# Optimization experiments

Hardware: AMD Instinct MI355X
Metric: run time of the kernel (lower is better)

## Reference

```python
import numpy as np
import jax, jax.numpy as jnp
from jax import lax

D_MODEL = 1024
BATCH = 2
SEQ = 8192
DEPTH = 2

GRID_W = 64
CTX_LEN = 256
M_HEADS = 4
M_DQK = 128
M_DV = 256
M_CHUNK = 64
M_QK = M_HEADS * M_DQK
M_V = M_HEADS * M_DV
M_GATES = 2 * 2 * M_HEADS
A_HEADS = 8
A_KV_HEADS = 2
A_GROUP = A_HEADS // A_KV_HEADS
A_HD = 128
A_Q = A_HEADS * A_HD
A_KV = A_KV_HEADS * A_HD
Q_BLOCK = 128
ROPE_THETA = 10000.0
C_WIDTH = D_MODEL
CONV_K = 3
D_FF = 4 * D_MODEL
N_MOD = 6
EPS = 1e-6
COL_SIZES = (M_QK, M_QK, M_V, M_V, M_GATES, A_Q, A_KV, A_KV, C_WIDTH, C_WIDTH, C_WIDTH, D_MODEL, D_MODEL, D_MODEL)
IN_COLS = sum(COL_SIZES)


def rms_norm(x, g):
    xf = x.astype(jnp.float32)
    y = xf * lax.rsqrt(jnp.mean(xf * xf, axis=-1, keepdims=True) + EPS)
    return (y * g).astype(x.dtype)


def modulate(x, shift, scale):
    return x * (1 + scale) + shift


def heads(t, n):
    return t.reshape(*t.shape[:-1], n, t.shape[-1] // n)


def split_columns(z):
    return jnp.split(z, np.cumsum(COL_SIZES)[:-1].tolist(), axis=-1)


def axial_rope_tables(n_tokens):
    rows = n_tokens // GRID_W
    row_idx = jnp.repeat(jnp.arange(rows), GRID_W)
    col_idx = jnp.tile(jnp.arange(GRID_W), rows)
    n_freq = A_HD // 4
    inv_freq = ROPE_THETA ** (-jnp.arange(n_freq, dtype=jnp.float32) / n_freq)
    pos = jnp.stack([row_idx, col_idx], axis=-1).astype(jnp.float32)
    ang = pos[:, :, None] * inv_freq
    return jnp.cos(ang), jnp.sin(ang)


def apply_rope(x, cos, sin):
    b, s, h, d = x.shape
    xr = x.astype(jnp.float32).reshape(b, s, h, 2, 2, d // 4)
    x1, x2 = xr[..., 0, :], xr[..., 1, :]
    cs = cos[None, :, None]
    sn = sin[None, :, None]
    out = jnp.stack([x1 * cs - x2 * sn, x1 * sn + x2 * cs], axis=-2)
    return out.reshape(b, s, h, d).astype(x.dtype)


def mlstm_scan(q, k, v, log_i, log_f, state):
    b, h, s, _ = q.shape
    dv = v.shape[-1]
    nc = s // M_CHUNK

    def chunks(t):
        return jnp.moveaxis(t.reshape(b, h, nc, M_CHUNK, *t.shape[3:]), 2, 0)

    tri = jnp.tril(jnp.ones((M_CHUNK, M_CHUNK), dtype=bool))

    def step(carry, inp):
        c_mat, n_vec, m = carry
        qc, kc, vc, ic, fc = inp
        bcum = jnp.cumsum(fc, axis=-1)
        d = jnp.where(tri, bcum[..., :, None] - bcum[..., None, :] + ic[..., None, :], -jnp.inf)
        inter = bcum + m[..., None]
        m_t = jnp.maximum(inter, jnp.max(d, axis=-1))
        w_intra = jnp.exp(d - m_t[..., None])
        w_inter = jnp.exp(inter - m_t)
        s_qk = jnp.einsum('bhtd,bhsd->bhts', qc, kc) * w_intra
        num = jnp.einsum('bhts,bhsv->bhtv', s_qk, vc) + w_inter[..., None] * jnp.einsum('bhtd,bhdv->bhtv', qc, c_mat)
        den = jnp.sum(s_qk, axis=-1) + w_inter * jnp.einsum('bhtd,bhd->bht', qc, n_vec)
        h_out = num / jnp.maximum(jnp.abs(den), jnp.exp(-m_t))[..., None]
        b_last = bcum[..., -1]
        g = b_last[..., None] - bcum + ic
        m_new = jnp.maximum(b_last + m, jnp.max(g, axis=-1))
        w_g = jnp.exp(g - m_new[..., None])
        w_c = jnp.exp(b_last + m - m_new)
        c_new = w_c[..., None, None] * c_mat + jnp.einsum('bhs,bhsd,bhsv->bhdv', w_g, kc, vc)
        n_new = w_c[..., None] * n_vec + jnp.einsum('bhs,bhsd->bhd', w_g, kc)
        return (c_new, n_new, m_new), h_out

    state, hs = lax.scan(step, state, (chunks(q), chunks(k), chunks(v), chunks(log_i), chunks(log_f)))
    return state, jnp.moveaxis(hs, 0, 2).reshape(b, h, s, dv)


def mlstm_inputs(parts, gate_b):
    mq, mk, mv, mg = parts[0], parts[1], parts[2], parts[4]
    bsz, n = mq.shape[:2]

    def hm(t):
        return jnp.swapaxes(heads(t, M_HEADS), 1, 2).astype(jnp.float32)

    gates = (mg.reshape(bsz, n, 2, 2, M_HEADS).astype(jnp.float32) + gate_b).transpose(0, 2, 3, 4, 1)
    return hm(mq) * (M_DQK ** -0.5), hm(mk), hm(mv), gates


def mlstm_bidirectional(q_l, k_l, v_l, g_l, q_c, k_c, v_c, g_c):
    bsz = q_l.shape[0]
    init = (jnp.zeros((bsz, M_HEADS, M_DQK, M_DV), jnp.float32),
            jnp.zeros((bsz, M_HEADS, M_DQK), jnp.float32),
            jnp.zeros((bsz, M_HEADS), jnp.float32))
    outs = []
    for direction in range(2):
        rev = (lambda t: jnp.flip(t, axis=2)) if direction == 1 else (lambda t: t)

        def run(q, k, v, g, state):
            return mlstm_scan(rev(q), rev(k), rev(v), rev(g[:, direction, 0]),
                              rev(jax.nn.log_sigmoid(g[:, direction, 1])), state)

        ctx_state, h_c = run(q_c, k_c, v_c, g_c, init)
        _, h_l = run(q_l, k_l, v_l, g_l, ctx_state)
        outs.append((rev(h_l), rev(h_c)))
    return outs[0][0] + outs[1][0], outs[0][1] + outs[1][1]


def mlstm_output(h, o_pre, gain):
    h = jnp.swapaxes(h, 1, 2)
    h = h * lax.rsqrt(jnp.mean(h * h, axis=-1, keepdims=True) + EPS)
    h = h.reshape(*h.shape[:2], M_V) * gain
    return (h * jax.nn.sigmoid(o_pre.astype(jnp.float32))).astype(o_pre.dtype)


def gqa_attend(q, k, v):
    s = jnp.einsum('bqhgd,bkhd->bhgqk', q, k).astype(jnp.float32) * (A_HD ** -0.5)
    p = jax.nn.softmax(s, axis=-1).astype(v.dtype)
    return jnp.einsum('bhgqk,bkhd->bqhgd', p, v)


def latent_attention(q, k_all, v_all):
    b, s = q.shape[:2]
    nb = s // Q_BLOCK
    qb = jnp.moveaxis(q.reshape(b, nb, Q_BLOCK, A_KV_HEADS, A_GROUP, A_HD), 1, 0)
    out = lax.map(lambda blk: gqa_attend(blk, k_all, v_all), qb)
    return jnp.moveaxis(out, 0, 1).reshape(b, s, A_Q)


def context_attention(q, k, v):
    b, n = q.shape[:2]
    return gqa_attend(q.reshape(b, n, A_KV_HEADS, A_GROUP, A_HD), k, v).reshape(b, n, A_Q)


def attn_q(parts, q_g):
    return rms_norm(heads(parts[5], A_HEADS), q_g)


def attn_kv(parts, k_g):
    return rms_norm(heads(parts[6], A_KV_HEADS), k_g), heads(parts[7], A_KV_HEADS)


def short_conv(u, w):
    up = jnp.pad(u, ((0, 0), (1, 1), (0, 0)))
    return w[0] * up[:, :-2] + w[1] * up[:, 1:-1] + w[2] * up[:, 2:]


def conv_branch(parts, w):
    u, gate_b, gate_c = parts[8], parts[9], parts[10]
    return gate_b * short_conv(gate_c * u, w)


def merge_branches(y_m, y_a, y_c, parts, w_pm, w_pa, w_pc, w_o):
    ga, gb, gc = parts[11], parts[12], parts[13]
    merged = (jax.nn.sigmoid(ga) * (y_m @ w_pm) + jax.nn.sigmoid(gb) * (y_a @ w_pa)
              + jax.nn.sigmoid(gc) * (y_c @ w_pc))
    return merged @ w_o


def squared_relu_mlp(h, w_up, w_down):
    return jnp.square(jax.nn.relu(h @ w_up)) @ w_down


def setup_inputs(seed: int = 0) -> dict:
    key = jax.random.key(seed)
    ks = jax.random.split(key, 24)
    nrm = jax.random.normal
    f32 = jnp.float32
    ib = 0.1 * nrm(ks[8], (DEPTH, 2, 1, M_HEADS), f32)
    fb = 3.0 + jnp.linspace(0.0, 3.0, M_HEADS, dtype=f32)[None, None, None, :] + 0.1 * nrm(ks[9], (DEPTH, 2, 1, M_HEADS), f32)
    return {
        'x': nrm(ks[0], (BATCH, SEQ, D_MODEL), f32),
        'c': nrm(ks[1], (BATCH, D_MODEL), f32),
        'ctx': nrm(ks[2], (BATCH, CTX_LEN, D_MODEL), f32),
        'c_ctx': nrm(ks[3], (D_MODEL,), f32),
        'w_ada': nrm(ks[4], (DEPTH, D_MODEL, N_MOD * D_MODEL), f32) * (0.5 * D_MODEL ** -0.5),
        'b_ada': 0.02 * nrm(ks[5], (DEPTH, N_MOD * D_MODEL), f32),
        'norm1': 1.0 + 0.05 * nrm(ks[6], (DEPTH, D_MODEL), f32),
        'norm2': 1.0 + 0.05 * nrm(ks[7], (DEPTH, D_MODEL), f32),
        'w_in': nrm(ks[10], (DEPTH, D_MODEL, IN_COLS), f32) * D_MODEL ** -0.5,
        'mlstm_gate_b': jnp.concatenate([ib, fb], axis=2),
        'mlstm_norm': 1.0 + 0.05 * nrm(ks[11], (DEPTH, M_V), f32),
        'q_norm': 1.0 + 0.05 * nrm(ks[12], (DEPTH, A_HD), f32),
        'k_norm': 1.0 + 0.05 * nrm(ks[13], (DEPTH, A_HD), f32),
        'conv_w': nrm(ks[14], (DEPTH, CONV_K, C_WIDTH), f32) * CONV_K ** -0.5,
        'w_proj_m': nrm(ks[15], (DEPTH, M_V, D_MODEL), f32) * M_V ** -0.5,
        'w_proj_a': nrm(ks[16], (DEPTH, A_Q, D_MODEL), f32) * A_Q ** -0.5,
        'w_proj_c': nrm(ks[17], (DEPTH, C_WIDTH, D_MODEL), f32) * C_WIDTH ** -0.5,
        'w_out': nrm(ks[18], (DEPTH, D_MODEL, D_MODEL), f32) * D_MODEL ** -0.5,
        'w_up': nrm(ks[19], (DEPTH, D_MODEL, D_FF), f32) * D_MODEL ** -0.5,
        'w_down': nrm(ks[20], (DEPTH, D_FF, D_MODEL), f32) * D_FF ** -0.5,
        'final_norm': 1.0 + 0.05 * nrm(ks[21], (D_MODEL,), f32),
    }


def reference(x, c, ctx, c_ctx, w_ada, b_ada, norm1, norm2, w_in, mlstm_gate_b, mlstm_norm, q_norm, k_norm,
              conv_w, w_proj_m, w_proj_a, w_proj_c, w_out, w_up, w_down, final_norm):
    cos, sin = axial_rope_tables(x.shape[1])
    for layer in range(DEPTH):
        need_ctx = layer < DEPTH - 1
        mod_l = jax.nn.silu(c) @ w_ada[layer] + b_ada[layer]
        mod_c = jax.nn.silu(c_ctx) @ w_ada[layer] + b_ada[layer]
        sh1, sc1, g1, sh2, sc2, g2 = jnp.split(mod_l[:, None, :], N_MOD, axis=-1)
        csh1, csc1, cg1, csh2, csc2, cg2 = jnp.split(mod_c, N_MOD, axis=-1)

        p_l = split_columns(modulate(rms_norm(x, norm1[layer]), sh1, sc1) @ w_in[layer])
        p_c = split_columns(modulate(rms_norm(ctx, norm1[layer]), csh1, csc1) @ w_in[layer])

        mq_l, mk_l, mv_l, mg_l = mlstm_inputs(p_l, mlstm_gate_b[layer])
        mq_c, mk_c, mv_c, mg_c = mlstm_inputs(p_c, mlstm_gate_b[layer])
        hm_l, hm_c = mlstm_bidirectional(mq_l, mk_l, mv_l, mg_l, mq_c, mk_c, mv_c, mg_c)
        ym_l = mlstm_output(hm_l, p_l[3], mlstm_norm[layer])

        aq_l = apply_rope(attn_q(p_l, q_norm[layer]), cos, sin)
        ak_l, av_l = attn_kv(p_l, k_norm[layer])
        ak_l = apply_rope(ak_l, cos, sin)
        ak_c, av_c = attn_kv(p_c, k_norm[layer])
        ya_l = latent_attention(aq_l, jnp.concatenate([ak_c, ak_l], axis=1), jnp.concatenate([av_c, av_l], axis=1))

        yc_l = conv_branch(p_l, conv_w[layer])

        x = x + g1 * merge_branches(ym_l, ya_l, yc_l, p_l, w_proj_m[layer], w_proj_a[layer], w_proj_c[layer], w_out[layer])
        x = x + g2 * squared_relu_mlp(modulate(rms_norm(x, norm2[layer]), sh2, sc2), w_up[layer], w_down[layer])

        if need_ctx:
            ym_c = mlstm_output(hm_c, p_c[3], mlstm_norm[layer])
            ya_c = context_attention(attn_q(p_c, q_norm[layer]), ak_c, av_c)
            yc_c = conv_branch(p_c, conv_w[layer])
            ctx = ctx + cg1 * merge_branches(ym_c, ya_c, yc_c, p_c, w_proj_m[layer], w_proj_a[layer], w_proj_c[layer], w_out[layer])
            ctx = ctx + cg2 * squared_relu_mlp(modulate(rms_norm(ctx, norm2[layer]), csh2, csc2), w_up[layer], w_down[layer])
    return rms_norm(x, final_norm)
```

## Files before the change

### kernel.hip

```cpp
#include <hip/hip_runtime.h>
#include <hip/hip_cooperative_groups.h>
#include <cstdio>
#include <cstdint>
namespace cg = cooperative_groups;

#ifndef MULTI_LAUNCH
#define MULTI_LAUNCH 0
#endif

typedef unsigned short bf16_t;
typedef short s16x8 __attribute__((ext_vector_type(8)));
typedef short s16x4 __attribute__((ext_vector_type(4)));
typedef float f32x4 __attribute__((ext_vector_type(4)));
typedef float f32x2 __attribute__((ext_vector_type(2)));
typedef unsigned u32x4 __attribute__((ext_vector_type(4)));
typedef unsigned u32x2 __attribute__((ext_vector_type(2)));

constexpr int D = 1024, TR = 16896, PB = 8448, NCTX = 256, SEQ = 8192, INC = 10768, DFF = 4096;
constexpr int NMT = TR / 128;
constexpr float EPS = 1e-6f;
constexpr float QSCALE = 0.08838834764831845f * 1.4426950408889634f;
constexpr float MQSCALE = 0.08838834764831845f;

constexpr size_t E1 = (size_t)TR * 1024 * 2;
// ... 221 lines not shown
    for (int i = 0; i < 4; ++i) { const int col = 256 * i + lane * 4; gv4[i] = *(const f32x4*)(gvec + col); sh4[i] = *(const f32x4*)(mod + col); sc4[i] = *(const f32x4*)(mod + 1024 + col); }
    float ss = 0.f;
#pragma unroll
    for (int i = 0; i < 4; ++i) ss += xv[i][0] * xv[i][0] + xv[i][1] * xv[i][1] + xv[i][2] * xv[i][2] + xv[i][3] * xv[i][3];
#pragma unroll
    for (int o = 32; o >= 1; o >>= 1) ss += shx(ss, o, lane);
    const float rstd = rsqrtf(ss * (1.f / 1024.f) + EPS);
#pragma unroll
    for (int i = 0; i < 4; ++i) {
#pragma unroll
      for (int e = 0; e < 4; ++e) xv[i][e] = (xv[i][e] * rstd * gv4[i][e]) * (1.f + sc4[i][e]) + sh4[i][e];
    }
#pragma unroll
    for (int i = 0; i < 4; ++i) {
      u32x2 o; o.x = pk2(xv[i][0], xv[i][1]); o.y = pk2(xv[i][2], xv[i][3]);
      *(u32x2*)(hout + (size_t)R * 1024 + 256 * i + lane * 4) = o;
    }
    if (which == 0) {
      float sj[16];
#pragma unroll
      for (int j = 0; j < 16; ++j) {
        float sacc = 0.f;
#pragma unroll
        for (int i = 0; i < 4; ++i) { const f32x4 wv = *(const f32x4*)(wgt + j * 1024 + 256 * i + lane * 4); sacc += xv[i][0] * wv[0] + xv[i][1] * wv[1] + xv[i][2] * wv[2] + xv[i][3] * wv[3]; }
        sj[j] = sacc;
      }
      const bool b5 = lane & 32, b4 = lane & 16, b3 = lane & 8, b2 = lane & 4;
      float a8[8], a4[4], a2[2];
#pragma unroll
      for (int j = 0; j < 8; ++j) { const float keep = b5 ? sj[8 + j] : sj[j], send = b5 ? sj[j] : sj[8 + j]; a8[j] = keep + shx(send, 32, lane); }
#pragma unroll
      for (int j = 0; j < 4; ++j) { const float keep = b4 ? a8[4 + j] : a8[j], send = b4 ? a8[j] : a8[4 + j]; a4[j] = keep + shx(send, 16, lane); }
#pragma unroll
      for (int j = 0; j < 2; ++j) { const float keep = b3 ? a4[2 + j] : a4[j], send = b3 ? a4[j] : a4[2 + j]; a2[j] = keep + shx(send, 8, lane); }
      float e = (b2 ? a2[1] : a2[0]) + shx(b2 ? a2[0] : a2[1], 4, lane);
      e += shx(e, 1, lane); e += shx(e, 2, lane);
      if ((lane & 3) == 0) ((float*)(P.ws + OFF_GATES))[(size_t)R * 16 + (lane >> 2)] = e + P.gate_b[layer * 16 + (lane >> 2)];
    }
  }
  if (which == 1 && layer == 0) { for (int it = blockIdx.x; it < CONV_A_ITEMS; it += gridDim.x) convert_item(P, 1, 0, it, (float*)smc); }
  if (which == 0 && layer == 1) { for (int it = blockIdx.x; it < CONV_B_ITEMS; it += gridDim.x) convert_item(P, 1, 1, it, (float*)smc); }
}

__device__ __forceinline__ bool gemm_unit(int i, int NTN, bool withCtx, bool& isBig, int& R0, int& nt) {
  const int x = blockIdx.x & 7, loc = blockIdx.x >> 3, nloc = gridDim.x >> 3;
  int j = loc + i * nloc;
  if (j < 8 * NTN) {
    const int jl = j & 63;
    isBig = true; nt = (j >> 6) * 8 + ((jl & 1) | ((jl >> 4) << 1)); R0 = big_R0(8 * x + ((jl >> 1) & 7)); return true;
  }
  j -= 8 * NTN;
  if (!withCtx) return false;
  const int sidx = x + 8 * j;
  if (sidx >= 4 * NTN) return false;
  isBig = false; nt = sidx % NTN; R0 = small_R0(sidx / NTN); return true;
}

template <int NT>
__device__ __forceinline__ void flush_pass(const bf16_t* smw, bf16_t* dst, int ld, int lane) {
  constexpr int LDW = 16 * NT + 8, CPR = 2 * NT;
#pragma unroll
  for (int j = 0; j < NT; ++j) {
    const int c = lane + 64 * j, row = c / CPR, cc = c % CPR;
    const u32x4 v = *(const u32x4*)(smw + row * LDW + cc * 8);
    *(u32x4*)(dst + (size_t)row * ld + cc * 8) = v;
  }
}
template <int MW, int LD>
__device__ __forceinline__ void store_nat(const f32x16 (&acc)[MW / 2][4], bf16_t* base, float scale, bf16_t* sm, int w, int lane) {
  const int r = lane & 31, h = lane >> 5;
  bf16_t* smw = sm + w * 32 * 136;
#pragma unroll
  for (int m = 0; m < MW / 2; ++m) {
#pragma unroll
    for (int q = 0; q < 4; ++q)
#pragma unroll
      for (int i = 0; i < 4; ++i)
#pragma unroll
        for (int n = 0; n < 4; ++n) smw[(8 * q + 4 * h + i) * 136 + 32 * n + r] = f2bf(acc[m][n][4 * q + i] * scale);
    flush_pass<8>(smw, base + (size_t)(16 * MW * w + 32 * m) * LD, LD, lane);
  }
}
template <int MW>
__device__ __forceinline__ void store_tr(const f32x16 (&acc)[MW / 2][4], bf16_t* base, bf16_t* sm, int w, int lane) {
  const int r = lane & 31, h = lane >> 5;
  constexpr int TOK = 16 * MW, LDW = TOK + 8, CPR = TOK / 8;
  bf16_t* smw = sm + 4 * 32 * 136 + w * 64 * 72;
#pragma unroll
  for (int ps = 0; ps < 2; ++ps) {
#pragma unroll
    for (int nn = 0; nn < 2; ++nn)
#pragma unroll
      for (int m = 0; m < MW / 2; ++m)
#pragma unroll
        for (int q = 0; q < 4; ++q) {
          u32x2 o; o.x = pk2(acc[m][2 * ps + nn][4 * q], acc[m][2 * ps + nn][4 * q + 1]); o.y = pk2(acc[m][2 * ps + nn][4 * q + 2], acc[m][2 * ps + nn][4 * q + 3]);
          *(u32x2*)(smw + (32 * nn + r) * LDW + 32 * m + 8 * q + 4 * h) = o;
        }
#pragma unroll
    for (int j = 0; j < CPR; ++j) {
      const int c = lane + 64 * j, row = c / CPR, cc = c % CPR;
      const u32x4 v = *(const u32x4*)(smw + row * LDW + cc * 8);
      *(u32x4*)(base + (size_t)(64 * ps + row) * PB + 16 * MW * w + cc * 8) = v;
    }
  }
}
template <int MW>
__device__ __forceinline__ void inproj_tile(const Params& P, int layer, int R0, int nt_, bf16_t* sm) {
  const int tid = otid(), lane = tid & 63, w = tid >> 6, r = lane & 31, h = lane >> 5;
  const bf16_t* h1 = slot(P, 0);
  const bf16_t* WinT = wbuf(P, W_IN);
  bf16_t* cu = slot(P, 1); bf16_t* cB = slot(P, 2);
  bf16_t* mq = slot(P, 3); bf16_t* mk = mq + (size_t)TR * 512;
  bf16_t* mkT = slot(P, 4); bf16_t* ak = mkT + (size_t)TR * 512; bf16_t* avT = ak + (size_t)TR * 256;
  bf16_t* mvT = slot(P, 5); bf16_t* mo = slot(P, 6); bf16_t* aq = slot(P, 7);
  const f32x2* rope = (const f32x2*)(P.ws + OFF_ROPE);
  f32x16 acc[MW / 2][4]; zero_acc<MW, 8>(acc);
  gemm_core<MW, 8>(h1 + (size_t)R0 * 1024, 1024, WinT + (size_t)nt_ * 128 * 1024, 1024, 1024, acc, sm);
  const int b = R0 / PB, p0 = R0 - b * PB, rw = 16 * MW * w;
  if (nt_ < 4) store_nat<MW, 512>(acc, mq + (size_t)R0 * 512 + nt_ * 128, MQSCALE, sm, w, lane);
  else if (nt_ < 8) { store_nat<MW, 512>(acc, mk + (size_t)R0 * 512 + (nt_ - 4) * 128, 1.f, sm, w, lane); store_tr<MW>(acc, mkT + (size_t)(b * 512 + (nt_ - 4) * 128) * PB + p0, sm, w, lane); }
  else if (nt_ < 16) store_tr<MW>(acc, mvT + (size_t)(b * 1024 + (nt_ - 8) * 128) * PB + p0, sm, w, lane);
  else if (nt_ < 24) store_nat<MW, 1024>(acc, mo + (size_t)R0 * 1024 + (nt_ - 16) * 128, 1.f, sm, w, lane);
  else if (nt_ < 34) {
    const bool isq = nt_ < 32;
    const float* gn = (isq ? P.qn : P.kn) + layer * 128;
    float gv[4];
#pragma unroll
    for (int n = 0; n < 4; ++n) gv[n] = gn[32 * n + r];
    const float scale = isq ? QSCALE : 1.f;
    bf16_t* smw = sm + w * 32 * 136;
#pragma unroll
    for (int m = 0; m < MW / 2; ++m) {
#pragma unroll
      for (int q = 0; q < 4; ++q)
#pragma unroll
        for (int i = 0; i < 4; ++i) {
          float v[4]; float ss = 0.f;
#pragma unroll
          for (int n = 0; n < 4; ++n) { v[n] = acc[m][n][4 * q + i]; ss += v[n] * v[n]; }
          ss += shx(ss, 1, lane); ss += shx(ss, 2, lane); ss += shx(ss, 4, lane); ss += shx(ss, 8, lane); ss += shx(ss, 16, lane);
          const float rstd = rsqrtf(ss * (1.f / 128.f) + EPS);
#pragma unroll
          for (int n = 0; n < 4; ++n) v[n] = v[n] * rstd * gv[n];
          if (p0 >= NCTX) {
            const int sidx = p0 - NCTX + rw + 32 * m + 8 * q + 4 * h + i, ri = sidx >> 6, ci = sidx & 63;
            const f32x2 a = rope[ri * 32 + r]; const float x1 = v[0], x2 = v[1];
            v[0] = x1 * a.x - x2 * a.y; v[1] = x1 * a.y + x2 * a.x;
            const f32x2 c2 = rope[ci * 32 + r]; const float y1 = v[2], y2 = v[3];
            v[2] = y1 * c2.x - y2 * c2.y; v[3] = y1 * c2.y + y2 * c2.x;
          }
#pragma unroll
          for (int n = 0; n < 4; ++n) smw[(8 * q + 4 * h + i) * 136 + 32 * n + r] = f2bf(v[n] * scale);
        }
      if (isq) flush_pass<8>(smw, aq + (size_t)(R0 + rw + 32 * m) * 1024 + (nt_ - 24) * 128, 1024, lane);
      else flush_pass<8>(smw, ak + (size_t)(R0 + rw + 32 * m) * 256 + (nt_ - 32) * 128, 256, lane);
    }
  }
  else if (nt_ < 36) store_tr<MW>(acc, avT + (size_t)(b * 256 + (nt_ - 34) * 128) * PB + p0, sm, w, lane);
  else if (nt_ < 44) store_nat<MW, 1024>(acc, cB + (size_t)R0 * 1024 + (nt_ - 36) * 128, 1.f, sm, w, lane);
  else {
    bf16_t* smw = sm + w * 32 * 72;
#pragma unroll
    for (int m = 0; m < MW / 2; ++m) {
#pragma unroll
      for (int q = 0; q < 4; ++q)
#pragma unroll
        for (int i = 0; i < 4; ++i)
#pragma unroll
          for (int n = 0; n < 2; ++n) smw[(8 * q + 4 * h + i) * 72 + 32 * n + r] = f2bf(acc[m][n][4 * q + i] * acc[m][n + 2][4 * q + i]);
      flush_pass<4>(smw, cu + (size_t)(R0 + rw + 32 * m) * 1024 + 64 * (nt_ - 44), 1024, lane);
    }
  }
}
__device__ void phase_inproj(const Params& P, int layer, char* smc) {
  bf16_t* sm = (bf16_t*)smc;
  for (int i = 0;; ++i) {
    bool big; int R0, nt;
    if (!gemm_unit(i, 60, true, big, R0, nt)) break;
    if (big) inproj_tile<4>(P, layer, R0, nt, sm); else inproj_tile<2>(P, layer, R0, nt, sm);
  }
}

__device__ void phase_conv(const Params& P, int layer) {
  const bf16_t* cu = slot(P, 1); bf16_t* cB = slot(P, 2);
  const float* cw = P.conv_w + (size_t)layer * 3 * 1024;
  const int tid = otid();
  const int stride = gridDim.x * 256;
  int idx = blockIdx.x * 256 + tid;
  const int ch = (idx & 127) * 8;
  float w0[8], w1[8], w2[8];
#pragma unroll
  for (int e = 0; e < 8; ++e) { w0[e] = cw[ch + e]; w1[e] = cw[1024 + ch + e]; w2[e] = cw[2048 + ch + e]; }
  const u32x4 z = {0u, 0u, 0u, 0u};
  auto loaditem = [&](int id, u32x4& c0, u32x4& c1, u32x4& c2, u32x4& bg) {
    const int R = id >> 7, p = R % PB;
    const bool hasL = !(p == 0 || p == NCTX), hasR = !(p == NCTX - 1 || p == PB - 1);
    c1 = *(const u32x4*)(cu + (size_t)R * 1024 + ch);
    c0 = hasL ? *(const u32x4*)(cu + (size_t)(R - 1) * 1024 + ch) : z;
    c2 = hasR ? *(const u32x4*)(cu + (size_t)(R + 1) * 1024 + ch) : z;
    bg = *(const u32x4*)(cB + (size_t)R * 1024 + ch);
  };
  u32x4 n0 = z, n1 = z, n2 = z, nb = z;
  if (idx < TR * 128) loaditem(idx, n0, n1, n2, nb);
  for (; idx < TR * 128; idx += stride) {
    const u32x4 c0 = n0, c1 = n1, c2 = n2, bg = nb;
    if (idx + stride < TR * 128) loaditem(idx + stride, n0, n1, n2, nb);
    u32x4 o;
#pragma unroll
    for (int q = 0; q < 4; ++q) {
      const float lo = bflo(bg[q]) * (w0[2 * q] * bflo(c0[q]) + w1[2 * q] * bflo(c1[q]) + w2[2 * q] * bflo(c2[q]));
      const float hi = bfhi(bg[q]) * (w0[2 * q + 1] * bfhi(c0[q]) + w1[2 * q + 1] * bfhi(c1[q]) + w2[2 * q + 1] * bfhi(c2[q]));
      o[q] = pk2(lo, hi);
    }
    *(u32x4*)(cB + (size_t)(idx >> 7) * 1024 + ch) = o;
  }
}

constexpr int ML_QS = 0, ML_KS = 8704, ML_KW = 17408, ML_VT = 26624, ML_CT = 30080, ML_VEC_B = 73216;
__device__ void mlstm_run(const Params& P, int wg, char* smc) {
  bf16_t* sm = (bf16_t*)smc;
  bf16_t* Qs = sm + ML_QS; bf16_t* Ks = sm + ML_KS; bf16_t* KWt = sm + ML_KW; bf16_t* Vt = sm + ML_VT; bf16_t* Ct = sm + ML_CT; bf16_t* Ps = Ks;
  float* Arow = (float*)(smc + ML_VEC_B); float* Bcol = Arow + 64; float* avec = Bcol + 64; float* wkv = avec + 64; float* eFs = wkv + 64;
  const int tid = otid(), lane = tid & 63, w = tid >> 6, lr = lane & 15, g = lane >> 4;
  const int slice = wg & 7, dir = (wg >> 3) & 1, h = (wg >> 4) & 3, b = wg >> 6, v0 = slice * 32;
  const bf16_t* mq = slot(P, 3); const bf16_t* mk = mq + (size_t)TR * 512; const bf16_t* mkT = slot(P, 4); const bf16_t* mvT = slot(P, 5);
  const float* G = (const float*)(P.ws + OFF_GATES);
  bf16_t* hdir = slot(P, dir == 0 ? 1 : 0);
  __syncthreads();
  for (int idx = tid; idx < 16 * LDT; idx += 256) Vt[32 * LDT + idx] = (idx < LDT) ? (bf16_t)0x3F80 : (bf16_t)0;
  f32x4 Cacc[2][3];
#pragma unroll
  for (int a = 0; a < 2; ++a)
#pragma unroll
    for (int n = 0; n < 3; ++n) Cacc[a][n] = (f32x4){0.f, 0.f, 0.f, 0.f};
  u32x4 rq[4], rk[4], rkt[4], rvt; float gi = 0.f, gf = 0.f;
  const int qs_r = tid >> 4, qs_c = (tid & 15) * 8;
  const int kt_d = tid >> 3, kt_s = (tid & 7) * 8;
  auto chunk_p0 = [&](int n) { const int c = (dir == 0) ? n : (n < 4 ? 3 - n : 135 - n); return c * 64; };
  auto prefetch = [&](int n) {
    const int p0 = chunk_p0(n); const size_t R0 = (size_t)b * PB + p0;
#pragma unroll
    for (int i = 0; i < 4; ++i) {
      rq[i] = *(const u32x4*)(mq + (R0 + qs_r + 16 * i) * 512 + h * 128 + qs_c);
      rk[i] = *(const u32x4*)(mk + (R0 + qs_r + 16 * i) * 512 + h * 128 + qs_c);
      rkt[i] = *(const u32x4*)(mkT + (size_t)(b * 512 + h * 128 + kt_d + 32 * i) * PB + p0 + kt_s);
    }
    rvt = *(const u32x4*)(mvT + (size_t)(b * 1024 + h * 256 + v0 + kt_d) * PB + p0 + kt_s);
    if (tid < 64) { gi = G[(R0 + tid) * 16 + dir * 8 + h]; gf = G[(R0 + tid) * 16 + dir * 8 + 4 + h]; }
  };
  prefetch(0);
  for (int n = 0; n < 132; ++n) {
    const int p0 = chunk_p0(n); const size_t R0 = (size_t)b * PB + p0;
    __syncthreads();
#pragma unroll
    for (int i = 0; i < 4; ++i) { *(u32x4*)(Qs + (qs_r + 16 * i) * 136 + qs_c) = rq[i]; *(u32x4*)(Ks + (qs_r + 16 * i) * 136 + qs_c) = rk[i]; }
    *(u32x4*)(Vt + kt_d * LDT + kt_s) = rvt;
#pragma unroll
    for (int a = 0; a < 2; ++a)
#pragma unroll
      for (int nv = 0; nv < 3; ++nv) { u32x2 o; o.x = pk2(Cacc[a][nv][0], Cacc[a][nv][1]); o.y = pk2(Cacc[a][nv][2], Cacc[a][nv][3]);
        *(u32x2*)(Ct + (16 * nv + lr) * 136 + 16 * (2 * w + a) + 4 * g) = o; }
    if (w == 0) {
      const float lf = fminf(gf, 0.f) - __logf(1.f + __expf(-fabsf(gf)));
      float bc = lf;
#pragma unroll
      for (int off = 1; off < 64; off <<= 1) {
        const float o = shl_(bc, ((dir == 0) ? lane - off : lane + off) & 63);
        const bool ok = (dir == 0) ? (lane >= off) : (lane + off < 64);
        if (ok) bc += o;
      }
      const float Ftot = shl_(bc, dir == 0 ? 63 : 0);
      Arow[lane] = bc; Bcol[lane] = gi - bc; avec[lane] = __expf(bc); wkv[lane] = __expf(Ftot - bc + gi);
      if (lane == 0) eFs[0] = __expf(Ftot);
    }
    __syncthreads();
    {
      const f32x4 wa = *(const f32x4*)(wkv + kt_s), wb = *(const f32x4*)(wkv + kt_s + 4);
#pragma unroll
      for (int i = 0; i < 4; ++i) {
        u32x4 o;
        o.x = pk2(bflo(rkt[i].x) * wa[0], bfhi(rkt[i].x) * wa[1]); o.y = pk2(bflo(rkt[i].y) * wa[2], bfhi(rkt[i].y) * wa[3]);
        o.z = pk2(bflo(rkt[i].z) * wb[0], bfhi(rkt[i].z) * wb[1]); o.w = pk2(bflo(rkt[i].w) * wb[2], bfhi(rkt[i].w) * wb[3]);
        *(u32x4*)(KWt + (kt_d + 32 * i) * LDT + kt_s) = o;
      }
    }
    s16x8 qf[4];
#pragma unroll
    for (int ks = 0; ks < 4; ++ks) qf[ks] = *(const s16x8*)(Qs + (16 * w + lr) * 136 + 32 * ks + 8 * g);
    f32x4 sT[4];
#pragma unroll
    for (int st = 0; st < 4; ++st) {
      sT[st] = (f32x4){0.f, 0.f, 0.f, 0.f};
#pragma unroll
      for (int ks = 0; ks < 4; ++ks) { const s16x8 kf = *(const s16x8*)(Ks + (16 * st + lr) * 136 + 32 * ks + 8 * g); sT[st] = __builtin_amdgcn_mfma_f32_16x16x32_bf16(kf, qf[ks], sT[st], 0, 0, 0); }
    }
    {
      const int t = 16 * w + lr; const float ar = Arow[t];
#pragma unroll
      for (int st = 0; st < 4; ++st) {
        const f32x4 bc4 = *(const f32x4*)(Bcol + 16 * st + 4 * g);
#pragma unroll
        for (int i = 0; i < 4; ++i) {
          const int s = 16 * st + 4 * g + i;
          const bool ok = (dir == 0) ? (s <= t) : (s >= t);
          sT[st][i] = ok ? sT[st][i] * __expf(ar + bc4[i]) : 0.f;
        }
      }
    }
    __syncthreads();
    if (n + 1 < 132) prefetch(n + 1);
// ... 100 lines not shown
    const int cb = (k0 >> 6) & 1;
    const bf16_t* Kc = Ksm + cb * ABUF; const bf16_t* Vc = Vsm + cb * ABUF;
    if (k0 + 64 < nkt) {
      stage(Ksm + (cb ^ 1) * ABUF, Vsm + (cb ^ 1) * ABUF);
      if (k0 + 128 < nkt) {
#pragma unroll
        for (int i = 0; i < 4; ++i) { rk[i] = *(const u32x4*)(kp + (size_t)(k0 + 128 + 16 * i) * 256); rv[i] = *(const u32x4*)(vp + (size_t)(32 * i) * PB + k0 + 128); }
      }
    }
    f32x16 S[2];
#pragma unroll
    for (int ks = 0; ks < 8; ++ks)
#pragma unroll
      for (int m = 0; m < 2; ++m) {
        const s16x8 kf = *(const s16x8*)(Kc + (32 * m + r) * 136 + 16 * ks + 8 * h);
        S[m] = __builtin_amdgcn_mfma_f32_32x32x16_bf16(kf, qf[ks], ks == 0 ? cinit : S[m], 0, 0, 0);
      }
    __builtin_amdgcn_sched_barrier(0);
    float mx = -1e30f;
#pragma unroll
    for (int m = 0; m < 2; ++m)
#pragma unroll
      for (int e = 0; e < 16; ++e) mx = fmaxf(mx, S[m][e]);
    mx = fmaxf(mx, shx(mx, 32, lane));
    if (__builtin_amdgcn_ballot_w64(mx > 8.f) != 0ull) {
      const float dlt = fmaxf(mx, 0.f), alpha = __builtin_amdgcn_exp2f(-dlt);
      mrun += dlt; lrun *= alpha;
#pragma unroll
      for (int d = 0; d < 4; ++d) O[d] = O[d] * alpha;
#pragma unroll
      for (int m = 0; m < 2; ++m)
#pragma unroll
        for (int e = 0; e < 16; ++e) S[m][e] -= dlt;
#pragma unroll
      for (int e = 0; e < 16; ++e) cinit[e] = -mrun;
    }
    float ls = 0.f;
#pragma unroll
    for (int m = 0; m < 2; ++m)
#pragma unroll
      for (int e = 0; e < 16; ++e) { const float pv = __builtin_amdgcn_exp2f(S[m][e]); S[m][e] = pv; ls += pv; }
    lrun += ls;
    s16x8 pf[2][2];
#pragma unroll
    for (int m = 0; m < 2; ++m)
#pragma unroll
      for (int sg = 0; sg < 2; ++sg) {
        u32x4 pk; pk.x = pk2(S[m][8 * sg + 0], S[m][8 * sg + 1]); pk.y = pk2(S[m][8 * sg + 2], S[m][8 * sg + 3]);
        pk.z = pk2(S[m][8 * sg + 4], S[m][8 * sg + 5]); pk.w = pk2(S[m][8 * sg + 6], S[m][8 * sg + 7]);
        pf[m][sg] = __builtin_bit_cast(s16x8, pk);
      }
    __builtin_amdgcn_sched_barrier(0);
#pragma unroll
    for (int m = 0; m < 2; ++m)
#pragma unroll
      for (int sg = 0; sg < 2; ++sg)
#pragma unroll
        for (int d = 0; d < 4; ++d) {
          const u32x2 lo = *(const u32x2*)(Vc + (32 * d + r) * LDV + 32 * m + 16 * sg + 4 * h);
          const u32x2 hi = *(const u32x2*)(Vc + (32 * d + r) * LDV + 32 * m + 16 * sg + 8 + 4 * h);
          u32x4 vv; vv.x = lo.x; vv.y = lo.y; vv.z = hi.x; vv.w = hi.y;
          O[d] = __builtin_amdgcn_mfma_f32_32x32x16_bf16(__builtin_bit_cast(s16x8, vv), pf[m][sg], O[d], 0, 0, 0);
        }
    __syncthreads();
  }
  {
    float l = lrun; l += shx(l, 32, lane);
    const float inv = 1.f / l;
    const int rrow = 32 * w + r;
    bf16_t* op = YA_DST(P, layer_) + (size_t)(b * PB + pq0 + rrow) * 1024 + head * 128 + 4 * h;
    if (half >= 0) {
      const int su = u - 896;
      op = (bf16_t*)(P.ws + OFF_PO) + ((size_t)(half * 128 + su) * 128 + rrow) * 128 + 4 * h;
      if (h == 0) ((f32x2*)(P.ws + OFF_ML))[(size_t)(half * 128 + su) * 128 + rrow] = (f32x2){mrun, l};
    }
#pragma unroll
    for (int d = 0; d < 4; ++d)
#pragma unroll
      for (int q = 0; q < 4; ++q) { u32x2 o; o.x = pk2(O[d][4 * q] * inv, O[d][4 * q + 1] * inv); o.y = pk2(O[d][4 * q + 2] * inv, O[d][4 * q + 3] * inv); *(u32x2*)(op + 32 * d + 8 * q) = o; }
  }
}

__device__ void phase_mix(const Params& P, int layer, char* smc) {
  for (int wg = blockIdx.x; wg < 128; wg += gridDim.x) mlstm_run(P, wg, smc);
  unsigned* cnt = (unsigned*)(P.ws + OFF_CNT) + layer;
  int* ubox = (int*)(smc + 74496);
  const int NUX = 896 + 512 + ((layer == 0) ? 32 : 0);
  for (;;) {
    __syncthreads();
    if (otid() == 0) ubox[0] = (int)atomicAdd(cnt, 1u);
    __syncthreads();
    const int it = ubox[0];
    if (it >= NUX) break;
    if (it < 896) attn_unit(P, layer, it, -1, smc);
    else if (it < 1408) attn_unit(P, layer, 896 + ((it - 896) >> 2), (it - 896) & 3, smc);
    else attn_unit(P, layer, 1024 + (it - 1408), -1, smc);
  }
}

__device__ void phase_fin(const Params& P, int layer) {
  const int tid = otid(), lane = tid & 63, w = tid >> 6;
  bf16_t* hf = slot(P, 1); const bf16_t* hb = slot(P, 0); const bf16_t* mo = slot(P, 6); bf16_t* h1n = slot(P, 3);
  const float* gain = P.mnorm + layer * 1024; const float* gvec = P.norm1 + layer * 1024;
  for (int R = blockIdx.x * 4 + w; R < TR; R += gridDim.x * 4) {
    const int b = R / PB, p = R - b * PB;
    if (layer == 1 && p < NCTX) continue;
    const int col = lane * 16;
    u32x4 ha[2], hc[2], og[2]; f32x4 gn[4];
#pragma unroll
    for (int q = 0; q < 2; ++q) { ha[q] = *(const u32x4*)(hf + (size_t)R * 1024 + col + 8 * q); hc[q] = *(const u32x4*)(hb + (size_t)R * 1024 + col + 8 * q); og[q] = *(const u32x4*)(mo + (size_t)R * 1024 + col + 8 * q); }
#pragma unroll
    for (int q = 0; q < 4; ++q) gn[q] = *(const f32x4*)(gain + col + 4 * q);
    const float* xr = xsrc_row(P, layer == 0, R);
    const float* mod = (const float*)(P.ws + OFF_MOD) + (size_t)(layer * 3 + (p < NCTX ? 2 : b)) * 6144;
    f32x4 xv[4], gv4[4], sh4[4], sc4[4];
#pragma unroll
    for (int i = 0; i < 4; ++i) { const int c4 = 256 * i + lane * 4; xv[i] = *(const f32x4*)(xr + c4); gv4[i] = *(const f32x4*)(gvec + c4); sh4[i] = *(const f32x4*)(mod + c4); sc4[i] = *(const f32x4*)(mod + 1024 + c4); }
    const bool split = (b == 1 && p >= NCTX && lane < 32);
    f32x2 ml[4]; u32x4 pa[4];
    if (split) {
      const int sl = p - NCTX, qb = sl >> 7, r = sl & 127, hd = lane >> 4, su = hd * 64 + qb;
      const f32x2* mlp = (const f32x2*)(P.ws + OFF_ML); const bf16_t* po = (const bf16_t*)(P.ws + OFF_PO);
#pragma unroll
      for (int q = 0; q < 4; ++q) { ml[q] = mlp[(size_t)(q * 128 + su) * 128 + r]; pa[q] = *(const u32x4*)(po + ((size_t)(q * 128 + su) * 128 + r) * 128 + (lane & 15) * 8); }
    }
    float v[16]; float ss = 0.f;
#pragma unroll
    for (int q = 0; q < 2; ++q)
#pragma unroll
      for (int e = 0; e < 4; ++e) { v[8 * q + 2 * e] = bflo(ha[q][e]) + bflo(hc[q][e]); v[8 * q + 2 * e + 1] = bfhi(ha[q][e]) + bfhi(hc[q][e]); }
#pragma unroll
    for (int e = 0; e < 16; ++e) ss += v[e] * v[e];
    ss += shx(ss, 1, lane); ss += shx(ss, 2, lane); ss += shx(ss, 4, lane); ss += shx(ss, 8, lane);
    const float rstd = rsqrtf(ss * (1.f / 256.f) + EPS);
    u32x4 ym[2];
#pragma unroll
    for (int q = 0; q < 2; ++q)
#pragma unroll
      for (int e = 0; e < 4; ++e) {
        const float lo = v[8 * q + 2 * e] * rstd * gn[2 * q + (e >> 1)][(2 * e) & 3] * sigmoidf_(bflo(og[q][e]));
        const float hi = v[8 * q + 2 * e + 1] * rstd * gn[2 * q + (e >> 1)][(2 * e + 1) & 3] * sigmoidf_(bfhi(og[q][e]));
        ym[q][e] = pk2(lo, hi);
      }
    float s2 = 0.f;
#pragma unroll
    for (int i = 0; i < 4; ++i) s2 += xv[i][0] * xv[i][0] + xv[i][1] * xv[i][1] + xv[i][2] * xv[i][2] + xv[i][3] * xv[i][3];
#pragma unroll
    for (int o = 32; o >= 1; o >>= 1) s2 += shx(s2, o, lane);
    const float rstd2 = rsqrtf(s2 * (1.f / 1024.f) + EPS);
    u32x2 hq[4];
#pragma unroll
    for (int i = 0; i < 4; ++i) {
#pragma unroll
      for (int e = 0; e < 4; ++e) xv[i][e] = (xv[i][e] * rstd2 * gv4[i][e]) * (1.f + sc4[i][e]) + sh4[i][e];
      hq[i].x = pk2(xv[i][0], xv[i][1]); hq[i].y = pk2(xv[i][2], xv[i][3]);
    }
#pragma unroll
    for (int q = 0; q < 2; ++q) *(u32x4*)(hf + (size_t)R * 1024 + col + 8 * q) = ym[q];
#pragma unroll
    for (int i = 0; i < 4; ++i) *(u32x2*)(h1n + (size_t)R * 1024 + 256 * i + lane * 4) = hq[i];
    if (split) {
      float mm = -1e30f;
#pragma unroll
      for (int q = 0; q < 4; ++q) mm = fmaxf(mm, ml[q].x);
      float wq[4], ws_ = 0.f;
#pragma unroll
      for (int q = 0; q < 4; ++q) { wq[q] = ml[q].y * __builtin_amdgcn_exp2f(ml[q].x - mm); ws_ += wq[q]; }
      const float inv = 1.f / ws_;
      float o8[8];
#pragma unroll
      for (int e = 0; e < 8; ++e) o8[e] = 0.f;
#pragma unroll
      for (int q = 0; q < 4; ++q) {
        const float wv = wq[q] * inv;
#pragma unroll
        for (int e = 0; e < 4; ++e) { o8[2 * e] += bflo(pa[q][e]) * wv; o8[2 * e + 1] += bfhi(pa[q][e]) * wv; }
      }
      u32x4 o;
#pragma unroll
      for (int e = 0; e < 4; ++e) o[e] = pk2(o8[2 * e], o8[2 * e + 1]);
      *(u32x4*)(YA_DST(P, layer) + (size_t)R * 1024 + 768 + lane * 8) = o;
    }
  }
}

template <int MW, int NT>
__device__ __forceinline__ void merge_tile(const Params& P, int layer, int R0, int nt_, bf16_t* sm) {
  const int tid = otid(), lane = tid & 63, w = tid >> 6, r = lane & 31, h = lane >> 5;
  constexpr int NQ = NT / 2, LDW = 16 * NT + 8;
  const bf16_t* h1n = slot(P, 3); bf16_t* merged = slot(P, 4);
  f32x16 mer[MW / 2][NQ]; zero_acc<MW, NT>(mer);
#pragma unroll 1
  for (int br = 0; br < 3; ++br) {
    f32x16 ga[MW / 2][NQ]; zero_acc<MW, NT>(ga);
    gemm_core<MW, NT>(h1n + (size_t)R0 * 1024, 1024, wbuf(P, W_IN) + (size_t)(7680 + 1024 * br + 16 * NT * nt_) * 1024, 1024, 1024, ga, sm);
    unsigned gp[MW / 2][NQ][8];
#pragma unroll
    for (int m = 0; m < MW / 2; ++m)
#pragma unroll
      for (int n = 0; n < NQ; ++n)
#pragma unroll
        for (int k = 0; k < 8; ++k) gp[m][n][k] = pk2(sigmoidf_(ga[m][n][2 * k]), sigmoidf_(ga[m][n][2 * k + 1]));
    f32x16 ya[MW / 2][NQ]; zero_acc<MW, NT>(ya);
    const bf16_t* yb = br == 1 ? YA_DST(P, layer) : slot(P, br == 0 ? 1 : 2);
    gemm_core<MW, NT>(yb + (size_t)R0 * 1024, 1024, wbuf(P, W_PM + (size_t)br * 2097152) + (size_t)(16 * NT * nt_) * 1024, 1024, 1024, ya, sm);
#pragma unroll
    for (int m = 0; m < MW / 2; ++m)
#pragma unroll
      for (int n = 0; n < NQ; ++n)
#pragma unroll
        for (int k = 0; k < 8; ++k) { mer[m][n][2 * k] += bflo(gp[m][n][k]) * ya[m][n][2 * k]; mer[m][n][2 * k + 1] += bfhi(gp[m][n][k]) * ya[m][n][2 * k + 1]; }
  }
  bf16_t* smw = sm + w * 32 * LDW;
#pragma unroll
  for (int m = 0; m < MW / 2; ++m) {
#pragma unroll
    for (int q = 0; q < 4; ++q)
#pragma unroll
      for (int i = 0; i < 4; ++i)
#pragma unroll
        for (int n = 0; n < NQ; ++n) smw[(8 * q + 4 * h + i) * LDW + 32 * n + r] = f2bf(mer[m][n][4 * q + i]);
    flush_pass<NT>(smw, merged + (size_t)(R0 + 16 * MW * w + 32 * m) * 1024 + 16 * NT * nt_, 1024, lane);
  }
}
__device__ void phase_merge(const Params& P, int layer, char* smc) {
  bf16_t* sm = (bf16_t*)smc;
  const int x = blockIdx.x & 7, loc = blockIdx.x >> 3, nloc = gridDim.x >> 3;
  for (int j = loc; j < 128; j += nloc) {
    const int jl = j & 63, mt = 16 * x + 8 * (j >> 6) + ((jl >> 1) & 7), nt = (jl & 1) | ((jl >> 4) << 1);
    merge_tile<2, 8>(P, layer, (mt >> 6) * PB + NCTX + (mt & 63) * 128, nt, sm);
  }
  if (layer == 0)
    for (int k = loc;; k += nloc) { const int sidx = x + 8 * k; if (sidx >= 64) break; merge_tile<2, 4>(P, layer, small_R0(sidx >> 4), sidx & 15, sm); }
}

template <int MW>
__device__ __forceinline__ void resid_tile(const Params& P, int layer, const bf16_t* A, int lda, int K, const bf16_t* Wt, int modchunk, bool srcInput, int R0, int nt_, bf16_t* sm, int kofs = 0, int klen = 0) {
  const int tid = otid(), lane = tid & 63, w = tid >> 6, r = lane & 31, h = lane >> 5;
  f32x16 acc[MW / 2][4]; zero_acc<MW, 8>(acc);
  gemm_core<MW, 8>(A + (size_t)R0 * lda + kofs, lda, Wt + (size_t)nt_ * 128 * K + kofs, K, klen ? klen : K, acc, sm);
  const float* gate = modrow(P, layer, R0) + modchunk * 1024 + nt_ * 128;
  float gv[4];
#pragma unroll
  for (int n = 0; n < 4; ++n) gv[n] = gate[32 * n + r];
  if (klen) {
#pragma unroll
    for (int m = 0; m < MW / 2; ++m)
#pragma unroll
      for (int q = 0; q < 4; ++q)
#pragma unroll
        for (int i = 0; i < 4; ++i) {
          float* xd = xdst_row(P, R0 + 16 * MW * w + 32 * m + 8 * q + 4 * h + i) + nt_ * 128;
#pragma unroll
          for (int n = 0; n < 4; ++n) atomicAdd(xd + 32 * n + r, gv[n] * acc[m][n][4 * q + i]);
        }
    return;
  }
  constexpr int NR = 8 * MW;
  float xin[2][4];
  {
    const float* xs = xsrc_row(P, srcInput, R0 + 16 * MW * w + 4 * h) + nt_ * 128;
#pragma unroll
    for (int n = 0; n < 4; ++n) xin[0][n] = xs[32 * n + r];
  }
#pragma unroll
  for (int j = 0; j < NR; ++j) {
    const int m = j >> 4, q = (j >> 2) & 3, i = j & 3;
    const int R = R0 + 16 * MW * w + 32 * m + 8 * q + 4 * h + i;
    if (j + 1 < NR) {
      const int jn = j + 1, Rn = R0 + 16 * MW * w + 32 * (jn >> 4) + 8 * ((jn >> 2) & 3) + 4 * h + (jn & 3);
      const float* xs = xsrc_row(P, srcInput, Rn) + nt_ * 128;
#pragma unroll
      for (int n = 0; n < 4; ++n) xin[(j + 1) & 1][n] = xs[32 * n + r];
// ... 161 lines not shown
```

Before: 4.747 ms.

## Write transposed tiles directly and reuse layer-0 h1 instead of recomputing

store_tr now writes the transposed k/v tiles straight from the accumulators to global memory with 8-byte stores, where before it staged them through shared memory into 16-byte row stores. In layer 0 the backward mLSTM output goes to the output buffer instead of slot 0. This keeps slot 0's adaLN-normalized h1 alive, so phase_fin skips recomputing and rewriting the normalized x and merge_tile reads slot 0 directly. The aim is to cut one norm pass, one write, and shared-memory traffic, at the cost of scattered narrow global stores in the transposed write and reliance on the output buffer as scratch.

```diff
diff --git a/kernel.hip b/kernel.hip
--- a/kernel.hip
+++ b/kernel.hip
@@ -327,28 +327,15 @@
   }
 }
 template <int MW>
-__device__ __forceinline__ void store_tr(const f32x16 (&acc)[MW / 2][4], bf16_t* base, bf16_t* sm, int w, int lane) {
+__device__ __forceinline__ void store_tr(const f32x16 (&acc)[MW / 2][4], bf16_t* base, int w, int lane) {
   const int r = lane & 31, h = lane >> 5;
-  constexpr int TOK = 16 * MW, LDW = TOK + 8, CPR = TOK / 8;
-  bf16_t* smw = sm + 4 * 32 * 136 + w * 64 * 72;
-#pragma unroll
-  for (int ps = 0; ps < 2; ++ps) {
-#pragma unroll
-    for (int nn = 0; nn < 2; ++nn)
-#pragma unroll
-      for (int m = 0; m < MW / 2; ++m)
-#pragma unroll
-        for (int q = 0; q < 4; ++q) {
-          u32x2 o; o.x = pk2(acc[m][2 * ps + nn][4 * q], acc[m][2 * ps + nn][4 * q + 1]); o.y = pk2(acc[m][2 * ps + nn][4 * q + 2], acc[m][2 * ps + nn][4 * q + 3]);
-          *(u32x2*)(smw + (32 * nn + r) * LDW + 32 * m + 8 * q + 4 * h) = o;
-        }
-#pragma unroll
-    for (int j = 0; j < CPR; ++j) {
-      const int c = lane + 64 * j, row = c / CPR, cc = c % CPR;
-      const u32x4 v = *(const u32x4*)(smw + row * LDW + cc * 8);
-      *(u32x4*)(base + (size_t)(64 * ps + row) * PB + 16 * MW * w + cc * 8) = v;
-    }
-  }
+  bf16_t* p = base + (size_t)r * PB + 16 * MW * w + 4 * h;
+#pragma unroll
+  for (int m = 0; m < MW / 2; ++m)
+#pragma unroll
+    for (int n = 0; n < 4; ++n)
+#pragma unroll
+      for (int q = 0; q < 4; ++q) { u32x2 o; o.x = pk2(acc[m][n][4 * q], acc[m][n][4 * q + 1]); o.y = pk2(acc[m][n][4 * q + 2], acc[m][n][4 * q + 3]); *(u32x2*)(p + (size_t)(32 * n) * PB + 32 * m + 8 * q) = o; }
 }
 template <int MW>
 __device__ __forceinline__ void inproj_tile(const Params& P, int layer, int R0, int nt_, bf16_t* sm) {
@@ -364,8 +351,8 @@
   gemm_core<MW, 8>(h1 + (size_t)R0 * 1024, 1024, WinT + (size_t)nt_ * 128 * 1024, 1024, 1024, acc, sm);
   const int b = R0 / PB, p0 = R0 - b * PB, rw = 16 * MW * w;
   if (nt_ < 4) store_nat<MW, 512>(acc, mq + (size_t)R0 * 512 + nt_ * 128, MQSCALE, sm, w, lane);
-  else if (nt_ < 8) { store_nat<MW, 512>(acc, mk + (size_t)R0 * 512 + (nt_ - 4) * 128, 1.f, sm, w, lane); store_tr<MW>(acc, mkT + (size_t)(b * 512 + (nt_ - 4) * 128) * PB + p0, sm, w, lane); }
-  else if (nt_ < 16) store_tr<MW>(acc, mvT + (size_t)(b * 1024 + (nt_ - 8) * 128) * PB + p0, sm, w, lane);
+  else if (nt_ < 8) { store_nat<MW, 512>(acc, mk + (size_t)R0 * 512 + (nt_ - 4) * 128, 1.f, sm, w, lane); store_tr<MW>(acc, mkT + (size_t)(b * 512 + (nt_ - 4) * 128) * PB + p0, w, lane); }
+  else if (nt_ < 16) store_tr<MW>(acc, mvT + (size_t)(b * 1024 + (nt_ - 8) * 128) * PB + p0, w, lane);
   else if (nt_ < 24) store_nat<MW, 1024>(acc, mo + (size_t)R0 * 1024 + (nt_ - 16) * 128, 1.f, sm, w, lane);
   else if (nt_ < 34) {
     const bool isq = nt_ < 32;
@@ -402,7 +389,7 @@
       else flush_pass<8>(smw, ak + (size_t)(R0 + rw + 32 * m) * 256 + (nt_ - 32) * 128, 256, lane);
     }
   }
-  else if (nt_ < 36) store_tr<MW>(acc, avT + (size_t)(b * 256 + (nt_ - 34) * 128) * PB + p0, sm, w, lane);
+  else if (nt_ < 36) store_tr<MW>(acc, avT + (size_t)(b * 256 + (nt_ - 34) * 128) * PB + p0, w, lane);
   else if (nt_ < 44) store_nat<MW, 1024>(acc, cB + (size_t)R0 * 1024 + (nt_ - 36) * 128, 1.f, sm, w, lane);
   else {
     bf16_t* smw = sm + w * 32 * 72;
@@ -463,7 +450,7 @@
 }
 
 constexpr int ML_QS = 0, ML_KS = 8704, ML_KW = 17408, ML_VT = 26624, ML_CT = 30080, ML_VEC_B = 73216;
-__device__ void mlstm_run(const Params& P, int wg, char* smc) {
+__device__ void mlstm_run(const Params& P, int layer, int wg, char* smc) {
   bf16_t* sm = (bf16_t*)smc;
   bf16_t* Qs = sm + ML_QS; bf16_t* Ks = sm + ML_KS; bf16_t* KWt = sm + ML_KW; bf16_t* Vt = sm + ML_VT; bf16_t* Ct = sm + ML_CT; bf16_t* Ps = Ks;
   float* Arow = (float*)(smc + ML_VEC_B); float* Bcol = Arow + 64; float* avec = Bcol + 64; float* wkv = avec + 64; float* eFs = wkv + 64;
@@ -471,7 +458,7 @@
   const int slice = wg & 7, dir = (wg >> 3) & 1, h = (wg >> 4) & 3, b = wg >> 6, v0 = slice * 32;
   const bf16_t* mq = slot(P, 3); const bf16_t* mk = mq + (size_t)TR * 512; const bf16_t* mkT = slot(P, 4); const bf16_t* mvT = slot(P, 5);
   const float* G = (const float*)(P.ws + OFF_GATES);
-  bf16_t* hdir = slot(P, dir == 0 ? 1 : 0);
+  bf16_t* hdir = dir == 0 ? slot(P, 1) : (layer == 0 ? (bf16_t*)P.out : slot(P, 0));
   __syncthreads();
   for (int idx = tid; idx < 16 * LDT; idx += 256) Vt[32 * LDT + idx] = (idx < LDT) ? (bf16_t)0x3F80 : (bf16_t)0;
   f32x4 Cacc[2][3];
@@ -738,7 +725,7 @@
 }
 
 __device__ void phase_mix(const Params& P, int layer, char* smc) {
-  for (int wg = blockIdx.x; wg < 128; wg += gridDim.x) mlstm_run(P, wg, smc);
+  for (int wg = blockIdx.x; wg < 128; wg += gridDim.x) mlstm_run(P, layer, wg, smc);
   unsigned* cnt = (unsigned*)(P.ws + OFF_CNT) + layer;
   int* ubox = (int*)(smc + 74496);
   const int NUX = 896 + 512 + ((layer == 0) ? 32 : 0);
@@ -756,7 +743,8 @@
 
 __device__ void phase_fin(const Params& P, int layer) {
   const int tid = otid(), lane = tid & 63, w = tid >> 6;
-  bf16_t* hf = slot(P, 1); const bf16_t* hb = slot(P, 0); const bf16_t* mo = slot(P, 6); bf16_t* h1n = slot(P, 3);
+  bf16_t* hf = slot(P, 1); const bf16_t* hb = layer == 0 ? (const bf16_t*)P.out : slot(P, 0); const bf16_t* mo = slot(P, 6); bf16_t* h1n = slot(P, 3);
+  const bool redo_h1 = layer != 0;
   const float* gain = P.mnorm + layer * 1024; const float* gvec = P.norm1 + layer * 1024;
   for (int R = blockIdx.x * 4 + w; R < TR; R += gridDim.x * 4) {
     const int b = R / PB, p = R - b * PB;
@@ -770,8 +758,10 @@
     const float* xr = xsrc_row(P, layer == 0, R);
     const float* mod = (const float*)(P.ws + OFF_MOD) + (size_t)(layer * 3 + (p < NCTX ? 2 : b)) * 6144;
     f32x4 xv[4], gv4[4], sh4[4], sc4[4];
-#pragma unroll
-    for (int i = 0; i < 4; ++i) { const int c4 = 256 * i + lane * 4; xv[i] = *(const f32x4*)(xr + c4); gv4[i] = *(const f32x4*)(gvec + c4); sh4[i] = *(const f32x4*)(mod + c4); sc4[i] = *(const f32x4*)(mod + 1024 + c4); }
+    if (redo_h1) {
+#pragma unroll
+      for (int i = 0; i < 4; ++i) { const int c4 = 256 * i + lane * 4; xv[i] = *(const f32x4*)(xr + c4); gv4[i] = *(const f32x4*)(gvec + c4); sh4[i] = *(const f32x4*)(mod + c4); sc4[i] = *(const f32x4*)(mod + 1024 + c4); }
+    }
     const bool split = (b == 1 && p >= NCTX && lane < 32);
     f32x2 ml[4]; u32x4 pa[4];
     if (split) {
@@ -798,23 +788,25 @@
         const float hi = v[8 * q + 2 * e + 1] * rstd * gn[2 * q + (e >> 1)][(2 * e + 1) & 3] * sigmoidf_(bfhi(og[q][e]));
         ym[q][e] = pk2(lo, hi);
       }
+    u32x2 hq[4];
+    if (redo_h1) {
     float s2 = 0.f;
 #pragma unroll
     for (int i = 0; i < 4; ++i) s2 += xv[i][0] * xv[i][0] + xv[i][1] * xv[i][1] + xv[i][2] * xv[i][2] + xv[i][3] * xv[i][3];
 #pragma unroll
     for (int o = 32; o >= 1; o >>= 1) s2 += shx(s2, o, lane);
     const float rstd2 = rsqrtf(s2 * (1.f / 1024.f) + EPS);
-    u32x2 hq[4];
 #pragma unroll
     for (int i = 0; i < 4; ++i) {
 #pragma unroll
       for (int e = 0; e < 4; ++e) xv[i][e] = (xv[i][e] * rstd2 * gv4[i][e]) * (1.f + sc4[i][e]) + sh4[i][e];
       hq[i].x = pk2(xv[i][0], xv[i][1]); hq[i].y = pk2(xv[i][2], xv[i][3]);
     }
+    }
 #pragma unroll
     for (int q = 0; q < 2; ++q) *(u32x4*)(hf + (size_t)R * 1024 + col + 8 * q) = ym[q];
 #pragma unroll
-    for (int i = 0; i < 4; ++i) *(u32x2*)(h1n + (size_t)R * 1024 + 256 * i + lane * 4) = hq[i];
+    for (int i = 0; i < 4; ++i) if (redo_h1) *(u32x2*)(h1n + (size_t)R * 1024 + 256 * i + lane * 4) = hq[i];
     if (split) {
       float mm = -1e30f;
 #pragma unroll
@@ -844,7 +836,7 @@
 __device__ __forceinline__ void merge_tile(const Params& P, int layer, int R0, int nt_, bf16_t* sm) {
   const int tid = otid(), lane = tid & 63, w = tid >> 6, r = lane & 31, h = lane >> 5;
   constexpr int NQ = NT / 2, LDW = 16 * NT + 8;
-  const bf16_t* h1n = slot(P, 3); bf16_t* merged = slot(P, 4);
+  const bf16_t* h1n = layer == 0 ? slot(P, 0) : slot(P, 3); bf16_t* merged = slot(P, 4);
   f32x16 mer[MW / 2][NQ]; zero_acc<MW, NT>(mer);
 #pragma unroll 1
   for (int br = 0; br < 3; ++br) {
```

New measurement: 4.668 ms. Within noise of the previous version (-1.7%).
